# Optimization experiments

Measured on AMD Instinct MI355X. Metric: run time of the kernel, lower is better.

The kernel has to match this reference:

```python
"""Hybrid bidirectional encoder layer (Hymba-style parallel head groups): Hyena order-2 bidirectional gated long convolution + FNet Fourier mixing, each branch Mamba-style SiLU-gated, one combined input projection and one output projection.

Inputs:  x_prompt (BATCH, SEQ, D_MODEL), x_sample (DEC_BATCH, DEC_SEQ, D_MODEL), shared weights.
Outputs: (y_prompt (BATCH, SEQ, D_MODEL), y_sample (DEC_BATCH, DEC_SEQ, D_MODEL)).
"""
import math
import jax, jax.numpy as jnp
from jax import lax

D_MODEL = 2048
BATCH = 1
SEQ = 16384
DEPTH = 1
DEC_BATCH = 2
DEC_SEQ = 8192

D_MIX = D_MODEL
D_HYENA = D_MIX // 2
D_FNET = D_MIX - D_HYENA
HYENA_HEADS = 8
HYENA_HEAD_DIM = D_HYENA // HYENA_HEADS
FNET_GROUPS = 4
FNET_GROUP_DIM = D_FNET // FNET_GROUPS
HYENA_ORDER = 2
N_DIR = 2
SHORT_CONV = 3
FILTER_EMB = 33
FILTER_HIDDEN = 64
DECAY_TARGET = 1e-2
FAST_DECAY_PCT = 0.3
SLOW_DECAY_PCT = 1.5
MIN_DECAY = math.log(DECAY_TARGET) / SLOW_DECAY_PCT
MAX_DECAY = math.log(DECAY_TARGET) / FAST_DECAY_PCT
EPS = 1e-6
D_PROJ = 3 * D_HYENA + D_HYENA + D_FNET + D_FNET


def rmsnorm(x, g):
    xf = x.astype(jnp.float32)
    y = xf * lax.rsqrt(jnp.mean(xf * xf, axis=-1, keepdims=True) + EPS)
    return y.astype(x.dtype) * g


def positional_features(L):
    bands = (FILTER_EMB - 1) // 2
    t = jnp.linspace(0.0, 1.0, L, dtype=jnp.float32)
    w = 2.0 * math.pi * jnp.arange(L, dtype=jnp.float32) / L
    f = jnp.linspace(1e-4, bands - 1, bands, dtype=jnp.float32)
    fw = w[:, None] * f[None, :]
    return jnp.concatenate([t[:, None], jnp.cos(fw), -jnp.sin(fw)], axis=-1)


def hyena_filters(L, w1, b1, w2, b2, w3, b3, w4, freq, dtype):
    z = positional_features(L).astype(dtype)
    h = jnp.sin(freq * (z @ w1 + b1))
    h = jnp.sin(freq * (h @ w2 + b2))
    h = jnp.sin(freq * (h @ w3 + b3))
    h = (h @ w4).astype(jnp.float32).reshape(L, HYENA_ORDER, N_DIR, D_HYENA)
    t = jnp.linspace(0.0, 1.0, L, dtype=jnp.float32)[:, None]
    deltas = jnp.tile(jnp.linspace(MIN_DECAY, MAX_DECAY, HYENA_HEAD_DIM, dtype=jnp.float32), HYENA_HEADS)
    decay = jnp.exp(-t * jnp.abs(deltas)[None, :])
    return h * decay[:, None, None, :]


def bidir_long_conv(v, h_fwd, h_bwd, skip):
    L = v.shape[1]
    n = 2 * L
    k = jnp.concatenate([h_fwd, jnp.zeros((1, h_fwd.shape[1]), jnp.float32), h_bwd[:0:-1]], axis=0)
    k_f = jnp.fft.rfft(k, n=n, axis=0)
    vf = v.astype(jnp.float32)
    v_f = jnp.fft.rfft(vf, n=n, axis=1)
    y = jnp.fft.irfft(v_f * k_f[None], n=n, axis=1)[:, :L]
    return (y + vf * skip.astype(jnp.float32)).astype(v.dtype)


def centred_short_conv(u, w, b):
    L = u.shape[1]
    up = jnp.pad(u, ((0, 0), (1, 1), (0, 0)))
    return up[:, :L] * w[0] + up[:, 1:L + 1] * w[1] + up[:, 2:] * w[2] + b


def mixer_layer(x, norm_g, w_in, conv_w, conv_b, filt_w1, filt_b1, filt_w2, filt_b2,
                filt_w3, filt_b3, filt_w4, filt_freq, filt_skip, fnet_w, fnet_b,
                norm_hy, norm_fn, w_out):
    B, L, _ = x.shape
    h = rmsnorm(x, norm_g)
    proj = h @ w_in
    u_hy = proj[..., :3 * D_HYENA]
    z_hy = proj[..., 3 * D_HYENA:4 * D_HYENA]
    u_fn = proj[..., 4 * D_HYENA:4 * D_HYENA + D_FNET]
    z_fn = proj[..., 4 * D_HYENA + D_FNET:]

    u_hy = centred_short_conv(u_hy, conv_w, conv_b)
    x1 = u_hy[..., :D_HYENA]
    x2 = u_hy[..., D_HYENA:2 * D_HYENA]
    v = u_hy[..., 2 * D_HYENA:]
    filt = hyena_filters(L, filt_w1, filt_b1, filt_w2, filt_b2, filt_w3, filt_b3,
                         filt_w4, filt_freq, x.dtype)
    zz = x1 * bidir_long_conv(v, filt[:, 0, 0], filt[:, 0, 1], filt_skip[0])
    zz = x2 * bidir_long_conv(zz, filt[:, 1, 0], filt[:, 1, 1], filt_skip[1])
    y_hy = rmsnorm(zz * jax.nn.silu(z_hy), norm_hy)

    ug = u_fn.astype(jnp.float32).reshape(B, L, FNET_GROUPS, FNET_GROUP_DIM)
    fg = jnp.fft.fft2(ug, axes=(1, 3), norm="ortho").real.astype(x.dtype)
    yg = jnp.einsum("blgc,gcd->blgd", fg, fnet_w) + fnet_b.reshape(FNET_GROUPS, FNET_GROUP_DIM)
    y_fn = rmsnorm(yg.reshape(B, L, D_FNET) * jax.nn.silu(z_fn), norm_fn)

    y = jnp.concatenate([y_hy, y_fn], axis=-1) @ w_out
    return x + y


def encoder_trunk(x, norm_g, w_in, conv_w, conv_b, filt_w1, filt_b1, filt_w2, filt_b2,
                  filt_w3, filt_b3, filt_w4, filt_freq, filt_skip, fnet_w, fnet_b,
                  norm_hy, norm_fn, w_out, final_norm):
    for l in range(DEPTH):
        x = mixer_layer(x, norm_g[l], w_in[l], conv_w[l], conv_b[l], filt_w1[l], filt_b1[l],
                        filt_w2[l], filt_b2[l], filt_w3[l], filt_b3[l], filt_w4[l],
                        filt_freq[l], filt_skip[l], fnet_w[l], fnet_b[l],
                        norm_hy[l], norm_fn[l], w_out[l])
    return rmsnorm(x, final_norm)


def setup_inputs(seed: int = 0) -> dict:
    key = jax.random.key(seed)
    ks = jax.random.split(key, 24)
    f32 = jnp.float32
    nrm = lambda k, shape, s: (jax.random.normal(k, shape, f32) * s)
    return {
        "x_prompt": nrm(ks[0], (BATCH, SEQ, D_MODEL), 1.0),
        "x_sample": nrm(ks[1], (DEC_BATCH, DEC_SEQ, D_MODEL), 1.0),
        "norm_g": 1.0 + nrm(ks[2], (DEPTH, D_MODEL), 0.01),
        "w_in": nrm(ks[3], (DEPTH, D_MODEL, D_PROJ), D_MODEL ** -0.5),
        "conv_w": nrm(ks[4], (DEPTH, SHORT_CONV, 3 * D_HYENA), SHORT_CONV ** -0.5),
        "conv_b": nrm(ks[5], (DEPTH, 3 * D_HYENA), 0.01),
        "filt_w1": nrm(ks[6], (DEPTH, FILTER_EMB, FILTER_HIDDEN), FILTER_EMB ** -0.5),
        "filt_b1": nrm(ks[7], (DEPTH, FILTER_HIDDEN), 0.01),
        "filt_w2": nrm(ks[8], (DEPTH, FILTER_HIDDEN, FILTER_HIDDEN), FILTER_HIDDEN ** -0.5),
        "filt_b2": nrm(ks[9], (DEPTH, FILTER_HIDDEN), 0.01),
        "filt_w3": nrm(ks[10], (DEPTH, FILTER_HIDDEN, FILTER_HIDDEN), FILTER_HIDDEN ** -0.5),
        "filt_b3": nrm(ks[11], (DEPTH, FILTER_HIDDEN), 0.01),
        "filt_w4": nrm(ks[12], (DEPTH, FILTER_HIDDEN, HYENA_ORDER * N_DIR * D_HYENA), 0.05 * FILTER_HIDDEN ** -0.5),
        "filt_freq": 1.0 + nrm(ks[13], (DEPTH, FILTER_HIDDEN), 0.01),
        "filt_skip": nrm(ks[14], (DEPTH, HYENA_ORDER, D_HYENA), 1.0),
        "fnet_w": nrm(ks[15], (DEPTH, FNET_GROUPS, FNET_GROUP_DIM, FNET_GROUP_DIM), FNET_GROUP_DIM ** -0.5),
        "fnet_b": nrm(ks[16], (DEPTH, D_FNET), 0.01),
        "norm_hy": 1.0 + nrm(ks[17], (DEPTH, D_HYENA), 0.01),
        "norm_fn": 1.0 + nrm(ks[18], (DEPTH, D_FNET), 0.01),
        "w_out": nrm(ks[19], (DEPTH, D_MIX, D_MODEL), D_MIX ** -0.5),
        "final_norm": 1.0 + nrm(ks[20], (D_MODEL,), 0.01),
    }


def reference(x_prompt, x_sample, norm_g, w_in, conv_w, conv_b, filt_w1, filt_b1, filt_w2,
              filt_b2, filt_w3, filt_b3, filt_w4, filt_freq, filt_skip, fnet_w, fnet_b,
              norm_hy, norm_fn, w_out, final_norm):
    y_prompt = encoder_trunk(x_prompt, norm_g, w_in, conv_w, conv_b, filt_w1, filt_b1, filt_w2,
                             filt_b2, filt_w3, filt_b3, filt_w4, filt_freq, filt_skip, fnet_w,
                             fnet_b, norm_hy, norm_fn, w_out, final_norm)
    y_sample = encoder_trunk(x_sample, norm_g, w_in, conv_w, conv_b, filt_w1, filt_b1, filt_w2,
                             filt_b2, filt_w3, filt_b3, filt_w4, filt_freq, filt_skip, fnet_w,
                             fnet_b, norm_hy, norm_fn, w_out, final_norm)
    return (y_prompt, y_sample)
```

## Files before the change

### kernel.hip

```cpp
#include <hip/hip_runtime.h>
#include <hip/hip_cooperative_groups.h>
#include <cstdio>
#include <cmath>
namespace cg = cooperative_groups;

#ifndef PROBE_REP
#define PROBE_REP -1
#endif
#ifndef N_LAUNCH_MODE
#define N_LAUNCH_MODE 1
#endif

#define HD __host__ __device__ __forceinline__
#define DV __device__ __forceinline__
#define LAS __attribute__((address_space(3)))
typedef unsigned short bf16_t;
typedef short bf16x8 __attribute__((ext_vector_type(8)));
typedef float f32x4 __attribute__((ext_vector_type(4)));
typedef float f32x16 __attribute__((ext_vector_type(16)));
typedef unsigned u32x4 __attribute__((ext_vector_type(4)));
typedef unsigned u32x2 __attribute__((ext_vector_type(2)));

constexpr int DM = 2048, NTOK = 32768, LP = 16384, LS = 8192, NTHR = 512;
constexpr size_t MiB = 1ull << 20;
// ... 120 lines not shown
        const int lo = b & ((1 << SH) - 1), hi = b >> SH;
        const int base = (hi << (SH + RL)) | lo;
        v2f* pb = (v2f*)lds + LPAD(base);
        v2f x[R];
#pragma unroll
        for (int e = 0; e < R; ++e) x[e] = (HALF && !INV && e >= R / 2) ? (v2f){0.f, 0.f} : pb[poff<SH>(e)];
        float c = 1.f, s = 0.f;
        if (SH > 0) sincos_rev((float)lo * (1.0f / (float)(1 << (SH + RL))), c, s);
        SCHED_FENCE();
        if (!INV) { dif_regs<RL, HALF>(x); SCHED_FENCE(); if (SH > 0) apply_tw<RL>(x, (v2f){c, -s}); }
        else { if (SH > 0) apply_tw<RL>(x, (v2f){c, s}); SCHED_FENCE(); dit_regs<RL, HALF>(x); }
        SCHED_FENCE();
#pragma unroll
        for (int e = 0; e < R; ++e) if (!(HALF && INV && e >= R / 2)) pb[poff<SH>(e)] = x[e];
    }
}

template <int NB> HD int pair_k(int tid, int i) { constexpr int IB = NB - 10; return ((tid & 63) << (3 + IB)) | ((tid >> 6) << IB) | i; }
template <int NB> HD int fz_k(int tp, int item) {
    constexpr int NBB = NB - 4;
    if (tp != 0) return ((int)brev((unsigned)item, 4) << NBB) | (int)brev((unsigned)tp, NBB - 1);
    if (item < 8) return ((int)brev((unsigned)item, 4) << NBB) | (1 << (NBB - 1));
    return (item - 8) << NBB;
}
template <int NB, int NSEQ> HD void kf_pairs(float2* lds, int tid, uint2* kf0, uint2* kf1) {
    constexpr int N = 1 << NB, TPS = NTHR / NSEQ;
#ifdef __HIP_DEVICE_COMPILE__
    asm volatile("" : "+v"(tid));
#endif
    const int q = tid / TPS, tp = tid % TPS, base = q * N;
    uint2* kf = q ? kf1 : kf0;
    for (int item = 0; item < 16; ++item) {
        const int k = fz_k<NB>(tp, item);
        float wc, ws; sincos_rev((float)k * (0.5f / (float)N), wc, ws);
        uint2 o;
        if (k == 0) {
            const float2 z0 = lds[LPAD(base)], zh = lds[LPAD(base + 1)];
            o.x = pack_h2(z0.x + z0.y, z0.x - z0.y); o.y = pack_h2(zh.x, -zh.y);
        } else {
            const float2 zk = lds[LPAD(base + (int)brev(k, NB))], zn = lds[LPAD(base + (int)brev(N - k, NB))];
            const float er = 0.5f * (zk.x + zn.x), ei = 0.5f * (zk.y - zn.y);
            const float orr = 0.5f * (zk.y + zn.y), oi = -0.5f * (zk.x - zn.x);
            const float pr = wc * orr + ws * oi, pi = wc * oi - ws * orr;
            o.x = pack_h2(er + pr, ei + pi); o.y = pack_h2(er - pr, -(ei - pi));
        }
        kf[item * TPS + tp] = o;
    }
}
template <int NB, int NSEQ> HD void kf_prefetch(const uint2* kf, int tid, uint2 (&sl)[16]) {
    constexpr int TPS = NTHR / NSEQ; const int tp = tid % TPS;
#pragma unroll
    for (int i = 0; i < 16; ++i) { const u32x2 v = ldnt2(kf + i * TPS + tp); sl[i].x = v.x; sl[i].y = v.y; }
}
template <int NB> HD void pair_mix(v2f& zk, v2f& zn, int k, uint2 sl) {
    constexpr int N = 1 << NB; const float invN = 1.0f / (float)N;
    const float k0 = h_lo(sl.x), k1 = h_hi(sl.x), k2 = h_lo(sl.y), k3 = h_hi(sl.y);
    float wc, ws; sincos_rev((float)k * (0.5f / (float)N), wc, ws);
    const float er = 0.5f * (zk.x + zn.x), ei = 0.5f * (zk.y - zn.y);
    const float orr = 0.5f * (zk.y + zn.y), oi = -0.5f * (zk.x - zn.x);
    const float pr = wc * orr + ws * oi, pi = wc * oi - ws * orr;
    const float xkr = er + pr, xki = ei + pi, xnr = er - pr, xni = -(ei - pi);
    const float ykr = xkr * k0 - xki * k1, yki = xkr * k1 + xki * k0;
    const float ynr = xnr * k2 - xni * k3, yni = xnr * k3 + xni * k2;
    const float yer = 0.5f * (ykr + ynr), yei = 0.5f * (yki - yni);
    const float dr = 0.5f * (ykr - ynr), di = 0.5f * (yki + yni);
    const float yor = dr * wc - di * ws, yoi = dr * ws + di * wc;
    zk = (v2f){(yer - yoi) * invN, (yei + yor) * invN};
    zn = (v2f){(yer + yoi) * invN, (-yei + yor) * invN};
}
template <int NB, int NSEQ> HD void conv_mid(float2* lds, int tid, const uint2 (&slots)[16]) {
    constexpr int N = 1 << NB, NBB = NB - 4, TPS = NTHR / NSEQ;
    const float invN = 1.0f / (float)N;
#ifdef __HIP_DEVICE_COMPILE__
    asm volatile("" : "+v"(tid));
#endif
    const int q = tid / TPS, tp = tid % TPS, base = q * N;
    const int bA = 2 * tp, bB = tp ? (int)brev((unsigned)((1 << NBB) - (int)brev((unsigned)bA, NBB)), NBB) : 1;
    v2f* pA = (v2f*)lds + LPAD(base + 16 * bA); v2f* pB = (v2f*)lds + LPAD(base + 16 * bB);
    v2f xa[16], xb[16];
#pragma unroll
    for (int e = 0; e < 16; ++e) { xa[e] = pA[e]; xb[e] = pB[e]; }
    dif_regs<4>(xa); dif_regs<4>(xb);
    if (tp != 0) {
#pragma unroll
        for (int e = 0; e < 16; ++e) pair_mix<NB>(xa[e], xb[15 - e], ((int)brev_c(e, 4) << NBB) | (int)brev((unsigned)tp, NBB - 1), slots[e]);
    } else {
#pragma unroll
        for (int e = 0; e < 8; ++e) pair_mix<NB>(xb[e], xb[15 - e], ((int)brev_c(e, 4) << NBB) | (1 << (NBB - 1)), slots[e]);
        {
            const float k0 = h_lo(slots[8].x), k1 = h_hi(slots[8].x), k2 = h_lo(slots[8].y), k3 = h_hi(slots[8].y);
            const v2f z0 = xa[0], zh = xa[1];
            const float y0 = (z0.x + z0.y) * k0, yn = (z0.x - z0.y) * k1;
            xa[0] = (v2f){0.5f * (y0 + yn) * invN, 0.5f * (y0 - yn) * invN};
            const float yr = zh.x * k2 + zh.y * k3, yi = zh.x * k3 - zh.y * k2;
            xa[1] = (v2f){yr * invN, -yi * invN};
        }
#pragma unroll
        for (int E = 1; E < 8; ++E) pair_mix<NB>(xa[brev_c(E, 4)], xa[brev_c(16 - E, 4)], E << NBB, slots[8 + E]);
    }
    dit_regs<4>(xa); dit_regs<4>(xb);
#pragma unroll
    for (int e = 0; e < 16; ++e) { pA[e] = xa[e]; pB[e] = xb[e]; }
}

template <int NB> HD uint2 kf_spec(v2f zk, v2f zn, int k) {
    constexpr int N = 1 << NB;
    float wc, ws; sincos_rev((float)k * (0.5f / (float)N), wc, ws);
    const float er = 0.5f * (zk.x + zn.x), ei = 0.5f * (zk.y - zn.y);
    const float orr = 0.5f * (zk.y + zn.y), oi = -0.5f * (zk.x - zn.x);
    const float pr = wc * orr + ws * oi, pi = wc * oi - ws * orr;
    uint2 o; o.x = pack_h2(er + pr, ei + pi); o.y = pack_h2(er - pr, -(ei - pi)); return o;
}
template <int NB, int NSEQ> HD void kf_mid(float2* lds, int tid, uint2* kf0, uint2* kf1) {
    constexpr int N = 1 << NB, NBB = NB - 4, TPS = NTHR / NSEQ;
#ifdef __HIP_DEVICE_COMPILE__
    asm volatile("" : "+v"(tid));
#endif
    const int q = tid / TPS, tp = tid % TPS, base = q * N;
    uint2* kf = (q ? kf1 : kf0) + tp;
    const int bA = 2 * tp, bB = tp ? (int)brev((unsigned)((1 << NBB) - (int)brev((unsigned)bA, NBB)), NBB) : 1;
    const v2f* pA = (const v2f*)lds + LPAD(base + 16 * bA); const v2f* pB = (const v2f*)lds + LPAD(base + 16 * bB);
    v2f xa[16], xb[16];
#pragma unroll
    for (int e = 0; e < 16; ++e) { xa[e] = pA[e]; xb[e] = pB[e]; }
    dif_regs<4>(xa); dif_regs<4>(xb);
    if (tp != 0) {
#pragma unroll
        for (int e = 0; e < 16; ++e) kf[e * TPS] = kf_spec<NB>(xa[e], xb[15 - e], ((int)brev_c(e, 4) << NBB) | (int)brev((unsigned)tp, NBB - 1));
    } else {
#pragma unroll
        for (int e = 0; e < 8; ++e) kf[e * TPS] = kf_spec<NB>(xb[e], xb[15 - e], ((int)brev_c(e, 4) << NBB) | (1 << (NBB - 1)));
        { const v2f z0 = xa[0], zh = xa[1]; uint2 o; o.x = pack_h2(z0.x + z0.y, z0.x - z0.y); o.y = pack_h2(zh.x, -zh.y); kf[8 * TPS] = o; }
#pragma unroll
        for (int E = 1; E < 8; ++E) kf[(8 + E) * TPS] = kf_spec<NB>(xa[brev_c(E, 4)], xa[brev_c(16 - E, 4)], E << NBB);
    }
}

namespace pg8 {
constexpr int BM = 256, BK = 64, HALF = 128, HTB = HALF * BK * 2, STAGE_BYTES = 8 * HTB, NXCD = 8, WGM = 8;
__host__ __device__ __forceinline__ int lds_byte(int r, int c) { const int st = (r >> 4) * 2 + (c >> 5), rr = r & 15, cc = c & 31, ob = rr * 64 + cc * 2; return st * 1024 + (ob ^ (((ob >> 9) & 1) << 5)); }
__host__ __device__ __forceinline__ void stage_rc(int b, int& R, int& C) { const int st = b / 1024, sb = b % 1024, swz = sb ^ (((sb >> 9) & 1) << 5); R = (st >> 1) * 16 + swz / 64; C = (st & 1) * 32 + (swz % 64) / 2; }
__host__ __device__ __forceinline__ int perm32(int rho) { const int n = rho >> 4, i = rho & 15; return 8 * (i >> 2) + 4 * n + (i & 3); }
struct Unit { int pm, pn; };
struct Gemm { const bf16_t* A; const bf16_t* Bt; int M, N, K; };
struct StaticOrder {
    int nM, nN, nwg, G, c;
    __host__ __device__ void init(int M, int N, int G_, int c_) { nM = M / BM; nN = N / BM; nwg = nM * nN; G = G_; c = c_; }
    __host__ __device__ bool next(int i, Unit& u) const {
        const long L = (long)i * G + c; if (L >= nwg) return false;
        int wgid = (int)L; { const int q = nwg / NXCD, r = nwg % NXCD, xcd = wgid % NXCD, off = wgid / NXCD; wgid = (xcd < r ? xcd * (q + 1) : r * (q + 1) + (xcd - r) * q) + off; }
        const int nig = WGM * nN, gid = wgid / nig, fm = gid * WGM, gsz = (nM - fm) < WGM ? (nM - fm) : WGM;
        u.pm = fm + ((wgid % nig) % gsz); u.pn = (wgid % nig) / gsz; return true;
    }
};
__device__ __forceinline__ unsigned cvt_pk_bf16(float lo, float hi) { unsigned r; asm volatile("v_cvt_pk_bf16_f32 %0, %1, %2" : "=v"(r) : "v"(lo), "v"(hi)); return r; }

template <class Epi>
__device__ __forceinline__ void gemm_phase(LAS unsigned char* lds, const Gemm g, const StaticOrder& S, const Epi& E) {
    const int tid = threadIdx.x, wid = __builtin_amdgcn_readfirstlane(tid >> 6), lane = tid & 63, wr = wid >> 2, wc = wid & 3, fr = lane & 15, fq = lane >> 4;
    const int K = g.K, nt = K / BK;
    unsigned voffA[2], voffB[2];
#pragma unroll
    for (int i = 0; i < 2; ++i) { int R, C; stage_rc(tid * 16 + i * 8192, R, C); const int Rb = Epi::PERM ? ((R & ~31) + perm32(R & 31)) : R;
        voffA[i] = (unsigned)(R * K + C) * 2u; voffB[i] = (unsigned)(Rb * K + C) * 2u; }
    const size_t kstep = (size_t)(BK * 2);
    const size_t hstep = (size_t)HALF * K * 2;
    const size_t tstep = 2 * hstep;
    const unsigned ldsw = (unsigned)wid * 1024u;
    const int aoff = lds_byte(wr * 64 + fr, fq * 8), boff = lds_byte(wc * 32 + fr, fq * 8);
#define PG8_SA(b, h) (((b) * 2 + (h)) * HTB)
#define PG8_SB(b, h) ((4 + (b) * 2 + (h)) * HTB)
#define PG8_STAGE(bufoff, gbase, voff) do { _Pragma("unroll") for (int _i = 0; _i < 2; ++_i) \
        __builtin_amdgcn_global_load_lds((const unsigned*)((const char*)(gbase) + (voff)[_i]), (LAS unsigned*)(lds + (bufoff) + ldsw + _i * 8192), 16, 0, 0); } while (0)
#define PG8_LDA(dst, b, h) do { _Pragma("unroll") for (int m = 0; m < 4; ++m) _Pragma("unroll") for (int k = 0; k < 2; ++k) dst[m][k] = *(const LAS bf16x8*)(lds + PG8_SA(b, h) + aoff + m * 2048 + k * 1024); } while (0)
#define PG8_LDB(dst, b, h) do { _Pragma("unroll") for (int n = 0; n < 2; ++n) _Pragma("unroll") for (int k = 0; k < 2; ++k) dst[n][k] = *(const LAS bf16x8*)(lds + PG8_SB(b, h) + boff + n * 2048 + k * 1024); } while (0)
#define PG8_MMA(ai, bj, At, Bt) do { __builtin_amdgcn_s_setprio(1); _Pragma("unroll") for (int m = 0; m < 4; ++m) _Pragma("unroll") for (int n = 0; n < 2; ++n) _Pragma("unroll") for (int k = 0; k < 2; ++k) \
        acc[ai][bj][m][n] = __builtin_amdgcn_mfma_f32_16x16x32_bf16(Bt[n][k], At[m][k], acc[ai][bj][m][n], 0, 0, 0); __builtin_amdgcn_s_setprio(0); } while (0)
#define PG8_WAIT_V(n) asm volatile("s_waitcnt vmcnt(" #n ")" ::: "memory")
#define PG8_WAIT_L(n) asm volatile("s_waitcnt lgkmcnt(" #n ")" ::: "memory")
#define PG8_BAR __builtin_amdgcn_s_barrier()
#define PG8_SCHED __builtin_amdgcn_sched_barrier(0)
    Unit cur, nxt; int ui = 0;
    if (!S.next(0, cur)) return;
    f32x4 acc[2][2][4][2];
#pragma unroll
    for (int a = 0; a < 2; ++a)
#pragma unroll
// ... 464 lines not shown
            const float skip = p.in[I_SKIP][o * 1024 + c];
            const int base = q * L;
            const unsigned aw[8] = {raw[u].a0.x, raw[u].a0.y, raw[u].a0.z, raw[u].a0.w, raw[u].a1.x, raw[u].a1.y, raw[u].a1.z, raw[u].a1.w};
#pragma unroll
            for (int e = 0; e < 8; ++e) { float x = h_lo(aw[e]) * (1.0f / 256.0f), y = h_hi(aw[e]) * (1.0f / 256.0f); if (j == 0 && e == 0) x += skip; fl[LPAD(base + 8 * j + e)] = make_float2(x, y); }
            const unsigned bw[8] = {raw[u].b0.x, raw[u].b0.y, raw[u].b0.z, raw[u].b0.w, raw[u].b1.x, raw[u].b1.y, raw[u].b1.z, raw[u].b1.w};
            const float nxt = (float)raw[u].nxt * (1.0f / 256.0f);
#pragma unroll
            for (int a = 0; a < 8; ++a) { const float y = h_hi(bw[a]) * (1.0f / 256.0f); const float x = (a < 7) ? h_lo(bw[a + 1]) * (1.0f / 256.0f) : nxt;
                fl[LPAD(base + L - 8 * j - 1 - a)] = make_float2(x, y); }
        }
        __syncthreads();
        if (NB == 14) { fft_pass<5, 9, false>(fl, tid); __syncthreads(); fft_pass<5, 4, false>(fl, tid); __syncthreads(); }
        else { fft_pass<5, 8, false>(fl, tid); __syncthreads(); fft_pass<4, 4, false>(fl, tid); __syncthreads(); }
        kf_load<NB>(p, H, (task + G < 2048 / NSEQ) ? task + G : task, tid, raw);
        kf_mid<NB, NSEQ>(fl, tid, KF + (size_t)(task * NSEQ) * SLOTS, KF + (size_t)(task * NSEQ + NSEQ - 1) * SLOTS);
        __syncthreads();
    }
}

template <int NB> DV void fft_fwd(float2* fl, int tid) {
    if (NB == 14) { fft_pass<5, 9, false>(fl, tid); __syncthreads(); fft_pass<5, 4, false>(fl, tid); __syncthreads(); fft_pass<4, 0, false>(fl, tid); __syncthreads(); }
    else { fft_pass<5, 8, false>(fl, tid); __syncthreads(); fft_pass<4, 4, false>(fl, tid); __syncthreads(); fft_pass<4, 0, false>(fl, tid); __syncthreads(); }
}
template <int NB> DV void fft_inv(float2* fl, int tid) {
    if (NB == 14) { fft_pass<4, 0, true>(fl, tid); __syncthreads(); fft_pass<5, 4, true>(fl, tid); __syncthreads(); fft_pass<5, 9, true>(fl, tid); __syncthreads(); }
    else { fft_pass<4, 0, true>(fl, tid); __syncthreads(); fft_pass<4, 4, true>(fl, tid); __syncthreads(); fft_pass<5, 8, true>(fl, tid); __syncthreads(); }
}
template <int NB> DV void fft_fwd_zh(float2* fl, int tid) {
    if (NB == 14) { fft_pass<5, 9, false, true>(fl, tid); __syncthreads(); fft_pass<5, 4, false>(fl, tid); __syncthreads(); fft_pass<4, 0, false>(fl, tid); __syncthreads(); }
    else { fft_pass<5, 8, false, true>(fl, tid); __syncthreads(); fft_pass<4, 4, false>(fl, tid); __syncthreads(); fft_pass<4, 0, false>(fl, tid); __syncthreads(); }
}
template <int NB> DV void fft_inv_lh(float2* fl, int tid) {
    if (NB == 14) { fft_pass<4, 0, true>(fl, tid); __syncthreads(); fft_pass<5, 4, true>(fl, tid); __syncthreads(); fft_pass<5, 9, true, true>(fl, tid); __syncthreads(); }
    else { fft_pass<4, 0, true>(fl, tid); __syncthreads(); fft_pass<4, 4, true>(fl, tid); __syncthreads(); fft_pass<5, 8, true, true>(fl, tid); __syncthreads(); }
}

struct ScRaw { u32x4 a0, a1; unsigned short lo, hi; };
DV ScRaw sc_load(const bf16_t* rowp  , int tl, int L) {
    ScRaw r; r.a0 = ldnt4(rowp + tl); r.a1 = ldnt4(rowp + tl + 8);
    r.lo = tl > 0 ? rowp[tl - 1] : (unsigned short)0; r.hi = (tl + 16 < L) ? rowp[tl + 16] : (unsigned short)0; return r;
}
DV void sc_compute(const ScRaw& r, float w0, float w1, float w2, float b, float (&v)[16]) {
    const unsigned aw[8] = {r.a0.x, r.a0.y, r.a0.z, r.a0.w, r.a1.x, r.a1.y, r.a1.z, r.a1.w};
    float u[18];
    u[0] = bf2f(r.lo); u[17] = bf2f(r.hi);
#pragma unroll
    for (int e = 0; e < 8; ++e) { u[1 + 2 * e] = bf2f(aw[e] & 0xffffu); u[2 + 2 * e] = bf2f(aw[e] >> 16); }
#pragma unroll
    for (int e = 0; e < 16; ++e) v[e] = u[e] * w0 + u[e + 1] * w1 + u[e + 2] * w2 + b;
}
DV void short_conv16(const bf16_t* rowp, int tl, int L, float w0, float w1, float w2, float b, float (&v)[16]) { const ScRaw r = sc_load(rowp, tl, L); sc_compute(r, w0, w1, w2, b, v); }

template <int NB> DV void hy_vload(const Params& p, int c, int tok0, int tid, ScRaw (&vraw)[2]) {
    constexpr int L = 1 << NB;
    const bf16_t* PT = (const bf16_t*)(p.ws + WS_B);
#pragma unroll
    for (int u = 0; u < 2; ++u) { const int ch = tid + u * NTHR, q = ch / (L / 16), j = ch % (L / 16); vraw[u] = sc_load(PT + (size_t)(2048 + c) * NTOK + tok0 + q * L, 16 * j, L); }
}
template <int NB> DV void hyena_task(const Params& p, float2* fl, int c, const uint2* KF, int tok0, ScRaw (&vraw)[2], int c_next) {
    constexpr int L = 1 << NB, NSEQ = (NB == 14) ? 1 : 2, SLOTS = L / 2;
    constexpr int NCH = (NSEQ * (L / 16)) / NTHR;
    static_assert(NCH == 2, "chunk geometry");
    int tid = threadIdx.x; asm volatile("" : "+v"(tid));
    bf16_t* PT = (bf16_t*)(p.ws + WS_B);
    const float* cw = p.in[I_CONVW]; const float* cb = p.in[I_CONVB];
    {
        const int col = 2048 + c;
        const float w0 = cw[col], w1 = cw[3072 + col], w2 = cw[6144 + col], b = cb[col];
#pragma unroll
        for (int u = 0; u < NCH; ++u) {
            const int ch = tid + u * NTHR, q = ch / (L / 16), j = ch % (L / 16);
            float v[16]; sc_compute(vraw[u], w0, w1, w2, b, v);
#pragma unroll
            for (int e = 0; e < 8; ++e) fl[LPAD(q * L + 8 * j + e)] = make_float2(v[2 * e], v[2 * e + 1]);
        }
    }
    __syncthreads();
    ScRaw raw[NCH];
    float w0 = 0.f, w1 = 0.f, w2 = 0.f, b = 0.f;
#pragma unroll 1
    for (int o = 0; o < 2; ++o) {
        if (NB == 14) { fft_pass<5, 9, false, true>(fl, tid); __syncthreads(); } else { fft_pass<5, 8, false, true>(fl, tid); __syncthreads(); }
        uint2 slots[16];
        kf_prefetch<NB, NSEQ>(KF + (size_t)(o * 1024 + c) * SLOTS, tid, slots);
        if (NB == 14) { fft_pass<5, 4, false>(fl, tid); __syncthreads(); } else { fft_pass<4, 4, false>(fl, tid); __syncthreads(); }
        conv_mid<NB, NSEQ>(fl, tid, slots);
        __syncthreads();
        if (NB == 14) { fft_pass<5, 4, true>(fl, tid); __syncthreads(); }
        else { fft_pass<4, 4, true>(fl, tid); __syncthreads(); }
        asm volatile("" : "+v"(tid));
        const int col = o * 1024 + c;
        w0 = cw[col]; w1 = cw[3072 + col]; w2 = cw[6144 + col]; b = cb[col];
#pragma unroll
        for (int u = 0; u < NCH; ++u) { const int ch = tid + u * NTHR, q = ch / (L / 16), j = ch % (L / 16); raw[u] = sc_load(PT + (size_t)col * NTOK + tok0 + q * L, 16 * j, L); }
        if (NB == 14) fft_pass<5, 9, true, true>(fl, tid); else fft_pass<5, 8, true, true>(fl, tid);
        __syncthreads();
        if (o == 1) break;
#pragma unroll
        for (int u = 0; u < NCH; ++u) {
            const int ch = tid + u * NTHR, q = ch / (L / 16), j = ch % (L / 16);
            float v[16]; sc_compute(raw[u], w0, w1, w2, b, v);
#pragma unroll
            for (int e = 0; e < 8; ++e) { const float2 z = fl[LPAD(q * L + 8 * j + e)]; fl[LPAD(q * L + 8 * j + e)] = make_float2(z.x * v[2 * e], z.y * v[2 * e + 1]); }
        }
        __syncthreads();
    }
    if (NB == 14) hy_vload<13>(p, c_next, LP, tid, vraw); else hy_vload<14>(p, c_next, 0, tid, vraw);
#pragma unroll
    for (int u = 0; u < NCH; ++u) {
        const int ch = tid + u * NTHR, q = ch / (L / 16), j = ch % (L / 16);
        bf16_t* op = PT + (size_t)(2048 + c) * NTOK + tok0 + q * L;
        float v[16]; sc_compute(raw[u], w0, w1, w2, b, v);
        float y[16];
#pragma unroll
        for (int e = 0; e < 8; ++e) { const float2 z = fl[LPAD(q * L + 8 * j + e)]; y[2 * e] = z.x * v[2 * e]; y[2 * e + 1] = z.y * v[2 * e + 1]; }
        u32x4 w0v, w1v;
        w0v.x = pack_bf2(y[0], y[1]); w0v.y = pack_bf2(y[2], y[3]); w0v.z = pack_bf2(y[4], y[5]); w0v.w = pack_bf2(y[6], y[7]);
        w1v.x = pack_bf2(y[8], y[9]); w1v.y = pack_bf2(y[10], y[11]); w1v.z = pack_bf2(y[12], y[13]); w1v.w = pack_bf2(y[14], y[15]);
        *(u32x4*)(op + 16 * j) = w0v; *(u32x4*)(op + 16 * j + 8) = w1v;
    }
    __syncthreads();
}
template <int NB> DV void fnet_task(const Params& p, float2* fl, int j, int tok0) {
    constexpr int L = 1 << NB, NSEQ = (NB == 14) ? 1 : 2;
    int tid = threadIdx.x; asm volatile("" : "+v"(tid));
    bf16_t* PT = (bf16_t*)(p.ws + WS_B);
    const float bias = p.in[I_FNB][j]; const float scale = 1.0f / sqrtf((float)L * 256.0f);
#pragma unroll
    for (int q = 0; q < NSEQ; ++q) {
        const bf16_t* rr = PT + (size_t)(3072 + j) * NTOK + tok0 + q * L; const bf16_t* ri = PT + (size_t)(4096 + j) * NTOK + tok0 + q * L;
        for (int t = tid; t < L / 8; t += NTHR) {
            const u32x4 a = *(const u32x4*)(rr + 8 * t), b = *(const u32x4*)(ri + 8 * t);
            const unsigned aw[4] = {a.x, a.y, a.z, a.w}, bw[4] = {b.x, b.y, b.z, b.w};
#pragma unroll
            for (int e = 0; e < 4; ++e) {
                fl[LPAD(q * L + (int)brev(8 * t + 2 * e, NB))] = make_float2(bf2f(aw[e] & 0xffffu), -bf2f(bw[e] & 0xffffu));
                fl[LPAD(q * L + (int)brev(8 * t + 2 * e + 1, NB))] = make_float2(bf2f(aw[e] >> 16), -bf2f(bw[e] >> 16));
            }
        }
    }
    __syncthreads();
    fft_inv<NB>(fl, tid);
#pragma unroll
    for (int q = 0; q < NSEQ; ++q) {
        bf16_t* op = PT + (size_t)(3072 + j) * NTOK + tok0 + q * L;
        for (int t = tid; t < L / 8; t += NTHR) {
            float y[8];
#pragma unroll
            for (int e = 0; e < 8; ++e) y[e] = fl[LPAD(q * L + 8 * t + e)].x * scale + bias;
            u32x4 w; w.x = pack_bf2(y[0], y[1]); w.y = pack_bf2(y[2], y[3]); w.z = pack_bf2(y[4], y[5]); w.w = pack_bf2(y[6], y[7]);
            *(u32x4*)(op + 8 * t) = w;
        }
    }
    __syncthreads();
}


template <int NB> DV void fnet2_task(const Params& p, float2* fl, int pr, int tok0, int rowbase) {
    constexpr int L = 1 << NB, NSEQ = (NB == 14) ? 1 : 2, IB = NB - 10, HN = L / 2;
    int tid = threadIdx.x; asm volatile("" : "+v"(tid));
    bf16_t* PT = (bf16_t*)(p.ws + WS_B);
    bf16_t* UR = PT + (size_t)4096 * NTOK; bf16_t* UI = UR + (size_t)1024 * 16384;
    float* NYQ = (float*)(p.ws + WS_NYQ);
#pragma unroll
    for (int q = 0; q < NSEQ; ++q) {
        const bf16_t* ra = PT + (size_t)(3072 + 2 * pr) * NTOK + tok0 + q * L; const bf16_t* rb = ra + NTOK;
        for (int t = tid; t < L / 8; t += NTHR) {
            const u32x4 a = ldnt4(ra + 8 * t), b = ldnt4(rb + 8 * t);
            const unsigned aw[4] = {a.x, a.y, a.z, a.w}, bw[4] = {b.x, b.y, b.z, b.w};
#pragma unroll
            for (int e = 0; e < 4; ++e) {
                fl[LPAD(q * L + 8 * t + 2 * e)] = make_float2(bf2f(aw[e] & 0xffffu), bf2f(bw[e] & 0xffffu));
                fl[LPAD(q * L + 8 * t + 2 * e + 1)] = make_float2(bf2f(aw[e] >> 16), bf2f(bw[e] >> 16));
            }
// ... 172 lines not shown
#pragma unroll
            for (int j = 0; j < 4; ++j) {
                const int c = j * 512 + lane * 8; const f32x4 g0 = *(const f32x4*)(fn + c), g1 = *(const f32x4*)(fn + c + 4);
                f32x4 v0, v1;
#pragma unroll
                for (int e = 0; e < 4; ++e) { v0[e] = r[8 * j + e] * s * g0[e]; v1[e] = r[8 * j + 4 + e] * s * g1[e]; }
                __builtin_nontemporal_store(v0, (f32x4*)(o + c)); __builtin_nontemporal_store(v1, (f32x4*)(o + c + 4)); } }
    }
}

DV void mix_phase(const Params& p, unsigned char* lds_raw) {
    unsigned char* ws = p.ws; const int G = gridDim.x, bx = blockIdx.x;
    const bf16_t* AG = (const bf16_t*)(ws + WS_B) + (size_t)1024 * NTOK; const bf16_t* B1 = (const bf16_t*)(ws + WS_BMIX); const bf16_t* B2 = B1 + 4 * 256 * 512;
#pragma unroll 1
    for (int j = 0; j < 8; ++j) { const int g = j >> 1, mir = j & 1;
        pg8::Gemm gm{AG + (size_t)g * 16384 * 512, (mir ? B2 : B1) + (size_t)g * 256 * 512, 16384, 256, 512};
        pg8::StaticOrder S; S.init(16384, 256, G, (bx + 8 * G - 64 * j) % G);
        pg8::EpiMix E{(bf16_t*)(ws + WS_B), p.in[I_FNB], g, mir};
        pg8::gemm_phase<pg8::EpiMix>((LAS unsigned char*)lds_raw, gm, S, E); }
    nyquist_fix(p);
}

__global__ void __launch_bounds__(NTHR, 2) mega(Params p) {
    extern __shared__ __attribute__((aligned(16))) unsigned char lds_raw[];
    float2* fl = (float2*)lds_raw;
    const int lo = p.ph_lo, hi = p.ph_hi, G = gridDim.x, bx = blockIdx.x;
    unsigned char* ws = p.ws;
#ifndef PH_MASK
#define PH_MASK 0x7ff
#endif
#define IN(k) (((PH_MASK >> (k)) & 1) && lo <= (k) && (k) < hi)
#define SEAM(k) do { if (IN(k) && IN((k) + 1)) xcd_barrier(bar); } while (0)
    XcdBarrier bar; bar.bar = (unsigned*)(ws + WS_BAR); bar.x = 0; bar.st = (volatile LAS unsigned*)((LAS unsigned char*)lds_raw + (LDS_BYTES - 16));
    if (hi - lo > 1) {
        if (threadIdx.x < 2) bar.st[threadIdx.x] = 0u;
        __syncthreads();
        bar = xcd_barrier_post((unsigned*)(ws + WS_BAR), bar.st);
    }
    if (lo < 0) cg::this_grid().sync();
#define PHASE(k, ...) do { if (IN(k)) { __VA_ARGS__ } SEAM(k); } while (0)
    PHASE(0, phase0(p, lds_raw););
    PHASE(1, h_gemm(p, lds_raw, (_Float16*)(ws + WS_B), 0, LP); h_gemm(p, lds_raw, (_Float16*)(ws + WS_B + (size_t)4096 * NTOK * 2), LP, LS););
    PHASE(2, kf_phase<14>(p, fl, (const _Float16*)(ws + WS_B), (uint2*)((unsigned char*)p.out + OUT_KFP)););
    PHASE(3,
        const bf16_t* XB = (const bf16_t*)(ws + WS_A); const bf16_t* W1T = (const bf16_t*)(ws + WS_W1T);
        { pg8::Gemm g{W1T, XB, 4096, NTOK, DM}; pg8::StaticOrder S; S.init(4096, NTOK, G, bx); pg8::EpiY E{(bf16_t*)(ws + WS_B), NTOK};
          pg8::gemm_phase<pg8::EpiY>((LAS unsigned char*)lds_raw, g, S, E); }
        { pg8::Gemm g{XB, W1T + (size_t)5120 * DM, NTOK, 2048, DM}; pg8::StaticOrder S; S.init(NTOK, 2048, G, bx); pg8::EpiY E{(bf16_t*)((unsigned char*)p.out + OUT_ZT), 2048};
          pg8::gemm_phase<pg8::EpiY>((LAS unsigned char*)lds_raw, g, S, E); }
    );
    PHASE(4, kf_phase<13>(p, fl, (const _Float16*)(ws + WS_B + (size_t)4096 * NTOK * 2), (uint2*)(ws + WS_A + 64 * MiB)););
    PHASE(5,
        const uint2* KFP = (const uint2*)((unsigned char*)p.out + OUT_KFP); const uint2* KFS = (const uint2*)(ws + WS_A + 64 * MiB);
        { ScRaw vraw[2]; if (bx < 1024) hy_vload<14>(p, bx, 0, threadIdx.x, vraw);
          for (int c = bx; c < 1024; c += G) { hyena_task<14>(p, fl, c, KFP, 0, vraw, c); hyena_task<13>(p, fl, c, KFS, LP, vraw, (c + G < 1024) ? c + G : c); } }
        for (int j = bx; j < 512; j += G) { fnet2_task<14>(p, fl, j, 0, 0); fnet2_task<13>(p, fl, j, LP, 8192); }
    );
    PHASE(6, utrans_phase(p, lds_raw););
    PHASE(7, mix_phase(p, lds_raw););
    PHASE(8, gate_phase(p, lds_raw););
    PHASE(9,
        pg8::Gemm g{(const bf16_t*)(ws + WS_A), (const bf16_t*)(ws + WS_WOT), NTOK, DM, DM}; pg8::StaticOrder S; S.init(NTOK, DM, G, bx);
        pg8::EpiY E{(bf16_t*)(ws + WS_B), DM};
        pg8::gemm_phase<pg8::EpiY>((LAS unsigned char*)lds_raw, g, S, E);
    );
    PHASE(10, final_phase(p););
#undef PHASE
#undef IN
#undef SEAM
}

constexpr int N_PHASES = 11;
#ifndef HOST_TEST
extern "C" void kernel_launch(void* const* d_in, const int* in_sizes, int n_in, void* d_out, int out_size, void* d_ws, size_t ws_size, hipStream_t stream) {
    static int grid = 0;
    if (grid == 0) {
        if (n_in != 21 || out_size != NTOK * DM || ws_size < WS_END) { fprintf(stderr, "kernel_launch: unexpected shapes (n_in %d out %d ws %zu)\n", n_in, out_size, ws_size); grid = -1; return; }
        int dev = 0, cus = 0, per_cu = 0;
        (void)hipGetDevice(&dev); (void)hipDeviceGetAttribute(&cus, hipDeviceAttributeMultiprocessorCount, dev);
        if (hipFuncSetAttribute((const void*)mega, hipFuncAttributeMaxDynamicSharedMemorySize, LDS_BYTES) != hipSuccess) { fprintf(stderr, "kernel_launch: hipFuncSetAttribute failed\n"); grid = -1; return; }
        if (hipOccupancyMaxActiveBlocksPerMultiprocessor(&per_cu, (const void*)mega, NTHR, LDS_BYTES) != hipSuccess || per_cu < 1) { fprintf(stderr, "kernel_launch: occupancy query says %d\n", per_cu); per_cu = 1; }
        (void)hipGetLastError();
        grid = cus;
    }
    if (grid < 0) return;
    Params p{};
    for (int i = 0; i < 21; ++i) p.in[i] = (const float*)d_in[i];
    p.out = (float*)d_out; p.ws = (unsigned char*)d_ws;
#if N_LAUNCH_MODE == 1
    p.ph_lo = 0; p.ph_hi = N_PHASES;
    if (hipMemsetAsync((unsigned char*)d_ws + WS_BAR, 0, XCD_BAR_WORDS * 4, stream) != hipSuccess) { fprintf(stderr, "kernel_launch: memset of the barrier words failed\n"); return; }
    void* args[] = {&p};
    hipError_t e = hipLaunchCooperativeKernel((const void*)mega, dim3(grid), dim3(NTHR), args, LDS_BYTES, stream);
    if (e != hipSuccess) fprintf(stderr, "cooperative launch failed: %s (grid %d)\n", hipGetErrorString(e), grid);
#else
    for (int k = 0; k < N_PHASES; ++k) for (int r = 0; r < (k == PROBE_REP ? 2 : 1); ++r) { p.ph_lo = k; p.ph_hi = k + 1; hipLaunchKernelGGL(mega, dim3(grid), dim3(NTHR), LDS_BYTES, stream, p); }
#endif
}
#endif
```

Measured before the change: 2.017 ms.

## Hoist twiddle sincos via angle addition and drop cross-task v prefetch

Result: no change. 2.018 ms (median of 2 runs) (+0.1%).

```diff
diff --git a/kernel.hip b/kernel.hip
--- a/kernel.hip
+++ b/kernel.hip
@@ -196,10 +196,9 @@
 #pragma unroll
     for (int i = 0; i < 16; ++i) { const u32x2 v = ldnt2(kf + i * TPS + tp); sl[i].x = v.x; sl[i].y = v.y; }
 }
-template <int NB> HD void pair_mix(v2f& zk, v2f& zn, int k, uint2 sl) {
+template <int NB> HD void pair_mix(v2f& zk, v2f& zn, float wc, float ws, uint2 sl) {
     constexpr int N = 1 << NB; const float invN = 1.0f / (float)N;
     const float k0 = h_lo(sl.x), k1 = h_hi(sl.x), k2 = h_lo(sl.y), k3 = h_hi(sl.y);
-    float wc, ws; sincos_rev((float)k * (0.5f / (float)N), wc, ws);
     const float er = 0.5f * (zk.x + zn.x), ei = 0.5f * (zk.y - zn.y);
     const float orr = 0.5f * (zk.y + zn.y), oi = -0.5f * (zk.x - zn.x);
     const float pr = wc * orr + ws * oi, pi = wc * oi - ws * orr;
@@ -225,12 +224,15 @@
 #pragma unroll
     for (int e = 0; e < 16; ++e) { xa[e] = pA[e]; xb[e] = pB[e]; }
     dif_regs<4>(xa); dif_regs<4>(xb);
+    float cB, sB; sincos_rev((float)(tp ? (int)brev((unsigned)tp, NBB - 1) : (1 << (NBB - 1))) * (0.5f / (float)N), cB, sB);
+#define TWC(E) (c32(E) * cB - s32(E) * sB)
+#define TWS(E) (s32(E) * cB + c32(E) * sB)
     if (tp != 0) {
 #pragma unroll
-        for (int e = 0; e < 16; ++e) pair_mix<NB>(xa[e], xb[15 - e], ((int)brev_c(e, 4) << NBB) | (int)brev((unsigned)tp, NBB - 1), slots[e]);
+        for (int e = 0; e < 16; ++e) pair_mix<NB>(xa[e], xb[15 - e], TWC(brev_c(e, 4)), TWS(brev_c(e, 4)), slots[e]);
     } else {
 #pragma unroll
-        for (int e = 0; e < 8; ++e) pair_mix<NB>(xb[e], xb[15 - e], ((int)brev_c(e, 4) << NBB) | (1 << (NBB - 1)), slots[e]);
+        for (int e = 0; e < 8; ++e) pair_mix<NB>(xb[e], xb[15 - e], TWC(brev_c(e, 4)), TWS(brev_c(e, 4)), slots[e]);
         {
             const float k0 = h_lo(slots[8].x), k1 = h_hi(slots[8].x), k2 = h_lo(slots[8].y), k3 = h_hi(slots[8].y);
             const v2f z0 = xa[0], zh = xa[1];
@@ -240,16 +242,14 @@
             xa[1] = (v2f){yr * invN, -yi * invN};
         }
 #pragma unroll
-        for (int E = 1; E < 8; ++E) pair_mix<NB>(xa[brev_c(E, 4)], xa[brev_c(16 - E, 4)], E << NBB, slots[8 + E]);
+        for (int E = 1; E < 8; ++E) pair_mix<NB>(xa[brev_c(E, 4)], xa[brev_c(16 - E, 4)], c32(E), s32(E), slots[8 + E]);
     }
     dit_regs<4>(xa); dit_regs<4>(xb);
 #pragma unroll
     for (int e = 0; e < 16; ++e) { pA[e] = xa[e]; pB[e] = xb[e]; }
 }
 
-template <int NB> HD uint2 kf_spec(v2f zk, v2f zn, int k) {
-    constexpr int N = 1 << NB;
-    float wc, ws; sincos_rev((float)k * (0.5f / (float)N), wc, ws);
+template <int NB> HD uint2 kf_spec(v2f zk, v2f zn, float wc, float ws) {
     const float er = 0.5f * (zk.x + zn.x), ei = 0.5f * (zk.y - zn.y);
     const float orr = 0.5f * (zk.y + zn.y), oi = -0.5f * (zk.x - zn.x);
     const float pr = wc * orr + ws * oi, pi = wc * oi - ws * orr;
@@ -268,15 +268,16 @@
 #pragma unroll
     for (int e = 0; e < 16; ++e) { xa[e] = pA[e]; xb[e] = pB[e]; }
     dif_regs<4>(xa); dif_regs<4>(xb);
+    float cB, sB; sincos_rev((float)(tp ? (int)brev((unsigned)tp, NBB - 1) : (1 << (NBB - 1))) * (0.5f / (float)N), cB, sB);
     if (tp != 0) {
 #pragma unroll
-        for (int e = 0; e < 16; ++e) kf[e * TPS] = kf_spec<NB>(xa[e], xb[15 - e], ((int)brev_c(e, 4) << NBB) | (int)brev((unsigned)tp, NBB - 1));
+        for (int e = 0; e < 16; ++e) kf[e * TPS] = kf_spec<NB>(xa[e], xb[15 - e], TWC(brev_c(e, 4)), TWS(brev_c(e, 4)));
     } else {
 #pragma unroll
-        for (int e = 0; e < 8; ++e) kf[e * TPS] = kf_spec<NB>(xb[e], xb[15 - e], ((int)brev_c(e, 4) << NBB) | (1 << (NBB - 1)));
+        for (int e = 0; e < 8; ++e) kf[e * TPS] = kf_spec<NB>(xb[e], xb[15 - e], TWC(brev_c(e, 4)), TWS(brev_c(e, 4)));
         { const v2f z0 = xa[0], zh = xa[1]; uint2 o; o.x = pack_h2(z0.x + z0.y, z0.x - z0.y); o.y = pack_h2(zh.x, -zh.y); kf[8 * TPS] = o; }
 #pragma unroll
-        for (int E = 1; E < 8; ++E) kf[(8 + E) * TPS] = kf_spec<NB>(xa[brev_c(E, 4)], xa[brev_c(16 - E, 4)], E << NBB);
+        for (int E = 1; E < 8; ++E) kf[(8 + E) * TPS] = kf_spec<NB>(xa[brev_c(E, 4)], xa[brev_c(16 - E, 4)], c32(E), s32(E));
     }
 }
 
@@ -847,75 +848,62 @@
 }
 DV void short_conv16(const bf16_t* rowp, int tl, int L, float w0, float w1, float w2, float b, float (&v)[16]) { const ScRaw r = sc_load(rowp, tl, L); sc_compute(r, w0, w1, w2, b, v); }
 
-template <int NB> DV void hy_vload(const Params& p, int c, int tok0, int tid, ScRaw (&vraw)[2]) {
-    constexpr int L = 1 << NB;
-    const bf16_t* PT = (const bf16_t*)(p.ws + WS_B);
-#pragma unroll
-    for (int u = 0; u < 2; ++u) { const int ch = tid + u * NTHR, q = ch / (L / 16), j = ch % (L / 16); vraw[u] = sc_load(PT + (size_t)(2048 + c) * NTOK + tok0 + q * L, 16 * j, L); }
-}
-template <int NB> DV void hyena_task(const Params& p, float2* fl, int c, const uint2* KF, int tok0, ScRaw (&vraw)[2], int c_next) {
+template <int NB> DV void hyena_task(const Params& p, float2* fl, int c, const uint2* KF, int tok0) {
     constexpr int L = 1 << NB, NSEQ = (NB == 14) ? 1 : 2, SLOTS = L / 2;
-    constexpr int NCH = (NSEQ * (L / 16)) / NTHR;
-    static_assert(NCH == 2, "chunk geometry");
     int tid = threadIdx.x; asm volatile("" : "+v"(tid));
     bf16_t* PT = (bf16_t*)(p.ws + WS_B);
     const float* cw = p.in[I_CONVW]; const float* cb = p.in[I_CONVB];
-    {
-        const int col = 2048 + c;
+#pragma unroll
+    for (int q = 0; q < NSEQ; ++q) {
+        const bf16_t* rp = PT + (size_t)(2048 + c) * NTOK + tok0 + q * L; const int col = 2048 + c;
         const float w0 = cw[col], w1 = cw[3072 + col], w2 = cw[6144 + col], b = cb[col];
-#pragma unroll
-        for (int u = 0; u < NCH; ++u) {
-            const int ch = tid + u * NTHR, q = ch / (L / 16), j = ch % (L / 16);
-            float v[16]; sc_compute(vraw[u], w0, w1, w2, b, v);
+        for (int j = tid; j < L / 16; j += NTHR) {
+            float v[16]; short_conv16(rp, 16 * j, L, w0, w1, w2, b, v);
 #pragma unroll
             for (int e = 0; e < 8; ++e) fl[LPAD(q * L + 8 * j + e)] = make_float2(v[2 * e], v[2 * e + 1]);
         }
     }
     __syncthreads();
-    ScRaw raw[NCH];
-    float w0 = 0.f, w1 = 0.f, w2 = 0.f, b = 0.f;
 #pragma unroll 1
     for (int o = 0; o < 2; ++o) {
-        if (NB == 14) { fft_pass<5, 9, false, true>(fl, tid); __syncthreads(); } else { fft_pass<5, 8, false, true>(fl, tid); __syncthreads(); }
+        if (NB == 14) { fft_pass<5, 9, false, true>(fl, tid); __syncthreads(); fft_pass<5, 4, false>(fl, tid); __syncthreads(); }
+        else { fft_pass<5, 8, false, true>(fl, tid); __syncthreads(); fft_pass<4, 4, false>(fl, tid); __syncthreads(); }
         uint2 slots[16];
         kf_prefetch<NB, NSEQ>(KF + (size_t)(o * 1024 + c) * SLOTS, tid, slots);
-        if (NB == 14) { fft_pass<5, 4, false>(fl, tid); __syncthreads(); } else { fft_pass<4, 4, false>(fl, tid); __syncthreads(); }
         conv_mid<NB, NSEQ>(fl, tid, slots);
         __syncthreads();
         if (NB == 14) { fft_pass<5, 4, true>(fl, tid); __syncthreads(); }
         else { fft_pass<4, 4, true>(fl, tid); __syncthreads(); }
         asm volatile("" : "+v"(tid));
         const int col = o * 1024 + c;
-        w0 = cw[col]; w1 = cw[3072 + col]; w2 = cw[6144 + col]; b = cb[col];
+        const float w0 = cw[col], w1 = cw[3072 + col], w2 = cw[6144 + col], b = cb[col];
+        constexpr int NCH = (NSEQ * (L / 16)) / NTHR;
+        static_assert(NCH == 2, "chunk geometry");
+        ScRaw raw[NCH];
 #pragma unroll
         for (int u = 0; u < NCH; ++u) { const int ch = tid + u * NTHR, q = ch / (L / 16), j = ch % (L / 16); raw[u] = sc_load(PT + (size_t)col * NTOK + tok0 + q * L, 16 * j, L); }
         if (NB == 14) fft_pass<5, 9, true, true>(fl, tid); else fft_pass<5, 8, true, true>(fl, tid);
         __syncthreads();
-        if (o == 1) break;
 #pragma unroll
         for (int u = 0; u < NCH; ++u) {
             const int ch = tid + u * NTHR, q = ch / (L / 16), j = ch % (L / 16);
+            bf16_t* op = PT + (size_t)(2048 + c) * NTOK + tok0 + q * L;
             float v[16]; sc_compute(raw[u], w0, w1, w2, b, v);
-#pragma unroll
-            for (int e = 0; e < 8; ++e) { const float2 z = fl[LPAD(q * L + 8 * j + e)]; fl[LPAD(q * L + 8 * j + e)] = make_float2(z.x * v[2 * e], z.y * v[2 * e + 1]); }
+            float y[16];
+#pragma unroll
+            for (int e = 0; e < 8; ++e) { const float2 z = fl[LPAD(q * L + 8 * j + e)]; y[2 * e] = z.x * v[2 * e]; y[2 * e + 1] = z.y * v[2 * e + 1]; }
+            if (o == 0) {
+#pragma unroll
+                for (int e = 0; e < 8; ++e) fl[LPAD(q * L + 8 * j + e)] = make_float2(y[2 * e], y[2 * e + 1]);
+            } else {
+                u32x4 w0v, w1v;
+                w0v.x = pack_bf2(y[0], y[1]); w0v.y = pack_bf2(y[2], y[3]); w0v.z = pack_bf2(y[4], y[5]); w0v.w = pack_bf2(y[6], y[7]);
+                w1v.x = pack_bf2(y[8], y[9]); w1v.y = pack_bf2(y[10], y[11]); w1v.z = pack_bf2(y[12], y[13]); w1v.w = pack_bf2(y[14], y[15]);
+                *(u32x4*)(op + 16 * j) = w0v; *(u32x4*)(op + 16 * j + 8) = w1v;
+            }
         }
         __syncthreads();
     }
-    if (NB == 14) hy_vload<13>(p, c_next, LP, tid, vraw); else hy_vload<14>(p, c_next, 0, tid, vraw);
-#pragma unroll
-    for (int u = 0; u < NCH; ++u) {
-        const int ch = tid + u * NTHR, q = ch / (L / 16), j = ch % (L / 16);
-        bf16_t* op = PT + (size_t)(2048 + c) * NTOK + tok0 + q * L;
-        float v[16]; sc_compute(raw[u], w0, w1, w2, b, v);
-        float y[16];
-#pragma unroll
-        for (int e = 0; e < 8; ++e) { const float2 z = fl[LPAD(q * L + 8 * j + e)]; y[2 * e] = z.x * v[2 * e]; y[2 * e + 1] = z.y * v[2 * e + 1]; }
-        u32x4 w0v, w1v;
-        w0v.x = pack_bf2(y[0], y[1]); w0v.y = pack_bf2(y[2], y[3]); w0v.z = pack_bf2(y[4], y[5]); w0v.w = pack_bf2(y[6], y[7]);
-        w1v.x = pack_bf2(y[8], y[9]); w1v.y = pack_bf2(y[10], y[11]); w1v.z = pack_bf2(y[12], y[13]); w1v.w = pack_bf2(y[14], y[15]);
-        *(u32x4*)(op + 16 * j) = w0v; *(u32x4*)(op + 16 * j + 8) = w1v;
-    }
-    __syncthreads();
 }
 template <int NB> DV void fnet_task(const Params& p, float2* fl, int j, int tok0) {
     constexpr int L = 1 << NB, NSEQ = (NB == 14) ? 1 : 2;
@@ -1194,8 +1182,7 @@
     PHASE(4, kf_phase<13>(p, fl, (const _Float16*)(ws + WS_B + (size_t)4096 * NTOK * 2), (uint2*)(ws + WS_A + 64 * MiB)););
     PHASE(5,
         const uint2* KFP = (const uint2*)((unsigned char*)p.out + OUT_KFP); const uint2* KFS = (const uint2*)(ws + WS_A + 64 * MiB);
-        { ScRaw vraw[2]; if (bx < 1024) hy_vload<14>(p, bx, 0, threadIdx.x, vraw);
-          for (int c = bx; c < 1024; c += G) { hyena_task<14>(p, fl, c, KFP, 0, vraw, c); hyena_task<13>(p, fl, c, KFS, LP, vraw, (c + G < 1024) ? c + G : c); } }
+        for (int c = bx; c < 1024; c += G) { hyena_task<14>(p, fl, c, KFP, 0); hyena_task<13>(p, fl, c, KFS, LP); }
         for (int j = bx; j < 512; j += G) { fnet2_task<14>(p, fl, j, 0, 0); fnet2_task<13>(p, fl, j, LP, 8192); }
     );
     PHASE(6, utrans_phase(p, lds_raw););
```
